# Kernel optimization log

Measured on AMD Instinct MI355X. Metric: run time of the kernel, lower is better.

Reference implementation:

```python
import jax, jax.numpy as jnp
from jax import lax

D_MODEL = 1024
BATCH = 32
SEQ = 256
DEPTH = 2
DEC_BATCH = 8
DEC_SEQ = 1024
PAST_LEN = 256

GRID_W = 64
Q_BLOCK = 128
CHUNK = 128
HEAD_DIM = 64
ATTN_W = D_MODEL // 2
N_HEADS = ATTN_W // HEAD_DIM
N_KV_HEADS = N_HEADS // 4
KV_W = N_KV_HEADS * HEAD_DIM
LRU_W = D_MODEL // 4
LRU_BLOCKS = 4
LRU_BW = LRU_W // LRU_BLOCKS
CONV_W = 4
RG_C = 8.0
MLP_W = D_MODEL // 4
MLP_GROUPS = 4
MLP_GW = MLP_W // MLP_GROUPS
MIX_W = ATTN_W + LRU_W + MLP_W
IN_W = ATTN_W + 2 * KV_W + 2 * LRU_W + 2 * MLP_W
SPLITS = (ATTN_W, ATTN_W + KV_W, ATTN_W + 2 * KV_W,
          ATTN_W + 2 * KV_W + LRU_W, ATTN_W + 2 * KV_W + 2 * LRU_W)
D_FF = 4 * D_MODEL
ROPE_THETA = 10000.0
ALPHA = (2 * DEPTH) ** 0.25
BETA = (8 * DEPTH) ** -0.25
EPS = 1e-6


def _layernorm(x, g, b):
    xf = x.astype(jnp.float32)
    mu = jnp.mean(xf, -1, keepdims=True)
    var = jnp.mean(jnp.square(xf - mu), -1, keepdims=True)
    return ((xf - mu) * lax.rsqrt(var + EPS) * g + b).astype(x.dtype)


def _rmsnorm(x, g):
    xf = x.astype(jnp.float32)
    return (xf * lax.rsqrt(jnp.mean(xf * xf, -1, keepdims=True) + EPS) * g).astype(x.dtype)


def _axial_rope(x):
    L = x.shape[1]
    rows = L // GRID_W
    pos_row = jnp.repeat(jnp.arange(rows), GRID_W).astype(jnp.float32)
    pos_col = jnp.tile(jnp.arange(GRID_W), rows).astype(jnp.float32)
    n_f = HEAD_DIM // 4
    inv = ROPE_THETA ** (-jnp.arange(n_f, dtype=jnp.float32) / n_f)
    ang = jnp.concatenate([pos_row[:, None] * inv, pos_col[:, None] * inv], -1)
    cos = jnp.cos(ang)[None, :, None, :]
    sin = jnp.sin(ang)[None, :, None, :]
    x1 = x[..., 0::2].astype(jnp.float32)
    x2 = x[..., 1::2].astype(jnp.float32)
    o = jnp.stack([x1 * cos - x2 * sin, x1 * sin + x2 * cos], -1)
    return o.reshape(x.shape).astype(x.dtype)


def _block_attention(q, k, v):
    B, Lq = q.shape[:2]
    G = N_HEADS // N_KV_HEADS
    nb = Lq // Q_BLOCK
    qb = q.reshape(B, nb, Q_BLOCK, N_KV_HEADS, G, HEAD_DIM).transpose(1, 0, 2, 3, 4, 5)
    scale = HEAD_DIM ** -0.5

    def one_block(qblk):
        s = jnp.einsum('bqkgd,btkd->bkgqt', qblk, k).astype(jnp.float32) * scale
        p = jax.nn.softmax(s, axis=-1).astype(v.dtype)
        return jnp.einsum('bkgqt,btkd->bqkgd', p, v)

    o = lax.map(one_block, qb)
    return o.transpose(1, 0, 2, 3, 4, 5).reshape(B, Lq, ATTN_W)


def _dwconv(x, w, b):
    L = x.shape[1]
    left = (CONV_W - 1) // 2
    right = CONV_W - 1 - left
    xp = jnp.pad(x, ((0, 0), (left, right), (0, 0)))
    return sum(xp[:, j:j + L] * w[j] for j in range(CONV_W)) + b


def _rglru_dir(x, wa, ba, wx, bx, lam, h0):
    B, L, _ = x.shape
    xb = x.reshape(B, L, LRU_BLOCKS, LRU_BW)
    r = jax.nn.sigmoid((jnp.einsum('blnc,ncd->blnd', xb, wa).reshape(B, L, LRU_W) + ba).astype(jnp.float32))
    i = jax.nn.sigmoid((jnp.einsum('blnc,ncd->blnd', xb, wx).reshape(B, L, LRU_W) + bx).astype(jnp.float32))
    log_a = -RG_C * jax.nn.softplus(-lam.astype(jnp.float32)) * r
    a = jnp.exp(log_a)
    u = jnp.sqrt(-jnp.expm1(2.0 * log_a)) * i * x.astype(jnp.float32)

    def combine(e1, e2):
        a1, b1 = e1
        a2, b2 = e2
        return a1 * a2, a2 * b1 + b2

    A, Bc = lax.associative_scan(combine, (a, u), axis=1)
    h = A * h0.astype(jnp.float32)[:, None, :] + Bc
    return h, h[:, -1]


def _rglru_bidir(x, lp, h0):
    hf, sf = _rglru_dir(x, lp['wa'][0], lp['ba'][0], lp['wx'][0], lp['bx'][0], lp['lam'][0], h0[:, 0])
    hb, sb = _rglru_dir(jnp.flip(x, 1), lp['wa'][1], lp['ba'][1], lp['wx'][1], lp['bx'][1],
                        lp['lam'][1], h0[:, 1])
    y = (hf + jnp.flip(hb, 1)).astype(x.dtype)
    return y, jnp.stack([sf, sb], 1).astype(x.dtype)


def _chunk_gmlp(zm, lp):
    z = jax.nn.gelu(zm)
    u, v = z[..., :MLP_W], z[..., MLP_W:]
    v = _layernorm(v, lp['mlp_g'], lp['mlp_b'])
    B, L, _ = v.shape
    vb = v.reshape(B, L // CHUNK, CHUNK, MLP_GROUPS, MLP_GW)
    s = jnp.einsum('gpq,bnqgc->bnpgc', lp['ws'], vb) + lp['bs'].T[None, None, :, :, None]
    return u * s.reshape(B, L, MLP_W)


def _mixer(h, lp, ctx):
    B, L, _ = h.shape
    z = h @ lp['w_in']
    q, k, v, xr, gr, zm = jnp.split(z, SPLITS, axis=-1)
    q = _rmsnorm(q.reshape(B, L, N_HEADS, HEAD_DIM), lp['q_g'])
    k = _rmsnorm(k.reshape(B, L, N_KV_HEADS, HEAD_DIM), lp['k_g'])
    v = v.reshape(B, L, N_KV_HEADS, HEAD_DIM)
    if ctx is None:
        attn = _block_attention(q, k, v)
        h0 = jnp.zeros((B, 2, LRU_W), h.dtype)
    else:
        ck, cv, cs = ctx
        keys = jnp.concatenate([ck, _axial_rope(k)], axis=1)
        vals = jnp.concatenate([cv, v], axis=1)
        attn = _block_attention(_axial_rope(q), keys, vals)
        h0 = cs
    xc = _dwconv(xr, lp['conv_w'], lp['conv_b'])
    y_lru, s_fin = _rglru_bidir(xc, lp, h0)
    y_lru = y_lru * jax.nn.gelu(gr)
    y_mlp = _chunk_gmlp(zm, lp)
    out = jnp.concatenate([attn, y_lru, y_mlp], axis=-1) @ lp['w_out']
    return out, k, v, s_fin


def _layer(x, mod, lp, ctx):
    sh1, sc1, g1, sh2, sc2, g2 = jnp.split(mod, 6, axis=-1)
    out, k, v, s = _mixer(x * (1 + sc1) + sh1, lp, ctx)
    x = _layernorm(ALPHA * x + g1 * out, lp['ln1_g'], lp['ln1_b'])
    hff = x * (1 + sc2) + sh2
    f = jnp.square(jax.nn.relu(hff @ lp['w_ff1'] + lp['b_ff1'])) @ lp['w_ff2'] + lp['b_ff2']
    x = _layernorm(ALPHA * x + g2 * f, lp['ln2_g'], lp['ln2_b'])
    return x, k, v, s


def setup_inputs(seed: int = 0) -> dict:
    key = jax.random.key(seed)
    ks = jax.random.split(key, 40)
    nrm = lambda i, shape, s: jax.random.normal(ks[i], shape, jnp.float32) * s
    a8 = jax.random.uniform(ks[20], (DEPTH, 2, LRU_W), jnp.float32, 0.9, 0.999)
    sig = a8 ** (1.0 / RG_C)
    lam = jnp.log(sig) - jnp.log1p(-sig)
    return {
        "x_prompt": nrm(0, (BATCH, SEQ, D_MODEL), 1.0),
        "x_sample": nrm(1, (DEC_BATCH, DEC_SEQ, D_MODEL), 1.0),
        "c": nrm(2, (DEC_BATCH, D_MODEL), 1.0),
        "cache_k": nrm(3, (DEC_BATCH, DEPTH, PAST_LEN, N_KV_HEADS, HEAD_DIM), 1.0),
        "cache_v": nrm(4, (DEC_BATCH, DEPTH, PAST_LEN, N_KV_HEADS, HEAD_DIM), 1.0),
        "state_lru": nrm(5, (DEC_BATCH, DEPTH, 2, LRU_W), 0.5),
        "c_ctx": nrm(6, (D_MODEL,), 1.0),
        "w_ada": nrm(7, (DEPTH, D_MODEL, 6 * D_MODEL), 0.5 * D_MODEL ** -0.5),
        "b_ada": nrm(8, (DEPTH, 6 * D_MODEL), 0.02),
        "w_in": nrm(9, (DEPTH, D_MODEL, IN_W), D_MODEL ** -0.5),
        "q_norm_g": 1.0 + nrm(10, (DEPTH, HEAD_DIM), 0.02),
        "k_norm_g": 1.0 + nrm(11, (DEPTH, HEAD_DIM), 0.02),
        "conv_w": nrm(12, (DEPTH, CONV_W, LRU_W), CONV_W ** -0.5),
        "conv_b": nrm(13, (DEPTH, LRU_W), 0.02),
        "lru_wa": nrm(14, (DEPTH, 2, LRU_BLOCKS, LRU_BW, LRU_BW), LRU_BW ** -0.5),
        "lru_ba": nrm(15, (DEPTH, 2, LRU_W), 0.02),
        "lru_wx": nrm(16, (DEPTH, 2, LRU_BLOCKS, LRU_BW, LRU_BW), LRU_BW ** -0.5),
        "lru_bx": nrm(17, (DEPTH, 2, LRU_W), 0.02),
        "lru_lam": lam,
        "mlp_norm_g": 1.0 + nrm(18, (DEPTH, MLP_W), 0.02),
        "mlp_norm_b": nrm(19, (DEPTH, MLP_W), 0.02),
        "mlp_ws": nrm(21, (DEPTH, MLP_GROUPS, CHUNK, CHUNK), 0.5 * CHUNK ** -0.5),
        "mlp_bs": 1.0 + nrm(22, (DEPTH, MLP_GROUPS, CHUNK), 0.02),
        "w_out": nrm(23, (DEPTH, MIX_W, D_MODEL), BETA * MIX_W ** -0.5),
        "ln1_g": 1.0 + nrm(24, (DEPTH, D_MODEL), 0.02),
        "ln1_b": nrm(25, (DEPTH, D_MODEL), 0.02),
        "w_ff1": nrm(26, (DEPTH, D_MODEL, D_FF), D_MODEL ** -0.5),
        "b_ff1": nrm(27, (DEPTH, D_FF), 0.02),
        "w_ff2": nrm(28, (DEPTH, D_FF, D_MODEL), BETA * D_FF ** -0.5),
        "b_ff2": nrm(29, (DEPTH, D_MODEL), 0.02),
        "ln2_g": 1.0 + nrm(30, (DEPTH, D_MODEL), 0.02),
        "ln2_b": nrm(31, (DEPTH, D_MODEL), 0.02),
    }


def reference(x_prompt, x_sample, c, cache_k, cache_v, state_lru, c_ctx, w_ada, b_ada, w_in,
              q_norm_g, k_norm_g, conv_w, conv_b, lru_wa, lru_ba, lru_wx, lru_bx, lru_lam,
              mlp_norm_g, mlp_norm_b, mlp_ws, mlp_bs, w_out, ln1_g, ln1_b, w_ff1, b_ff1,
              w_ff2, b_ff2, ln2_g, ln2_b):
    y_prompt = x_prompt
    y_sample = x_sample
    new_k, new_v, new_s = [], [], []
    for l in range(DEPTH):
        lp = dict(w_in=w_in[l], q_g=q_norm_g[l], k_g=k_norm_g[l], conv_w=conv_w[l], conv_b=conv_b[l],
                  wa=lru_wa[l], ba=lru_ba[l], wx=lru_wx[l], bx=lru_bx[l], lam=lru_lam[l],
                  mlp_g=mlp_norm_g[l], mlp_b=mlp_norm_b[l], ws=mlp_ws[l], bs=mlp_bs[l],
                  w_out=w_out[l], ln1_g=ln1_g[l], ln1_b=ln1_b[l], w_ff1=w_ff1[l], b_ff1=b_ff1[l],
                  w_ff2=w_ff2[l], b_ff2=b_ff2[l], ln2_g=ln2_g[l], ln2_b=ln2_b[l])
        mod_ctx = (jax.nn.silu(c_ctx) @ w_ada[l] + b_ada[l])[None, None, :]
        mod_lat = (jax.nn.silu(c) @ w_ada[l] + b_ada[l])[:, None, :]
        y_prompt, k_l, v_l, s_l = _layer(y_prompt, mod_ctx, lp, None)
        new_k.append(k_l)
        new_v.append(v_l)
        new_s.append(s_l)
        y_sample, _, _, _ = _layer(y_sample, mod_lat, lp,
                                   (cache_k[:, l], cache_v[:, l], state_lru[:, l]))
    new_cache_k = jnp.stack(new_k, axis=1)
    new_cache_v = jnp.stack(new_v, axis=1)
    new_state_lru = jnp.stack(new_s, axis=1)
    return (y_prompt, y_sample, new_cache_k, new_cache_v, new_state_lru)
```

## Files before the change

### kernel.hip

```cpp
#include <hip/hip_runtime.h>
#include <hip/hip_cooperative_groups.h>
#include <cstdio>
#include <cstdint>
namespace cg = cooperative_groups;

#ifndef MULTI_LAUNCH
#define MULTI_LAUNCH 0
#endif

typedef unsigned short bf16_t;
using bf16x8 = __attribute__((ext_vector_type(8))) short;
using f32x4 = __attribute__((ext_vector_type(4))) float;
#define DEV __device__ __forceinline__
#define VTID ((int)(threadIdx.x & 255))
#define VBID ((int)(blockIdx.x * 2 + (threadIdx.x >> 8)))
#define VNB ((int)(gridDim.x * 2))

constexpr int MT = 16384;
constexpr int NPHASE = 18;
constexpr size_t OFF_YK = 16777216, OFF_YV = OFF_YK + 2097152, OFF_ST = OFF_YV + 2097152;
constexpr float ALPHA = 1.41421356237f;
constexpr float QSCALE = 0.125f * 1.4426950408889634f;
constexpr int SMEM_BYTES = 131072;

struct Params {
  const float *x_prompt, *x_sample, *c, *cache_k, *cache_v, *state_lru, *c_ctx, *w_ada, *b_ada, *w_in,
      *q_g, *k_g, *conv_w, *conv_b, *lru_wa, *lru_ba, *lru_wx, *lru_bx, *lru_lam, *mlp_g, *mlp_b, *mlp_ws, *mlp_bs,
      *w_out, *ln1_g, *ln1_b, *w_ff1, *b_ff1, *w_ff2, *b_ff2, *ln2_g, *ln2_b;
  float* out;
  bf16_t *wt_in, *wt_out, *wt_ff1, *wt_ff2, *wt_lru;
  float *mod, *rope;
  bf16_t *abuf;
  bf16_t *zf;
  float *au;
  bf16_t *kb_lat, *vt_lat;
  bf16_t *kb_ctx, *vt_ctx;
  unsigned *bar;
};

union U8 { uint4 u; bf16x8 v; bf16_t h[8]; unsigned w[4]; };

DEV float bf2f(bf16_t h) { return __uint_as_float(((unsigned)h) << 16); }
DEV bf16_t f2bf(float f) { unsigned u = __float_as_uint(f); u += 0x7fffu + ((u >> 16) & 1u); return (bf16_t)(u >> 16); }
DEV unsigned pack2(float a, float b) { unsigned r; asm volatile("v_cvt_pk_bf16_f32 %0, %1, %2" : "=v"(r) : "v"(a), "v"(b)); return r; }
DEV float gelu_t(float x) { float y = 0.7978845608028654f * (x + 0.044715f * x * x * x); float t = 1.f - 2.f * __builtin_amdgcn_rcpf(1.f + __expf(2.f * y)); return 0.5f * x * (1.f + t); }
DEV float sigmoidf_(float x) { return __builtin_amdgcn_rcpf(1.f + __expf(-x)); }
DEV int cond_of(int m) { return m < 8192 ? 0 : 1 + ((m - 8192) >> 10); }
DEV f32x4 mfma16(bf16x8 a, bf16x8 b, f32x4 c) { return __builtin_amdgcn_mfma_f32_16x16x32_bf16(a, b, c, 0, 0, 0); }
DEV float wave_sum(float v) {
#pragma unroll
  for (int o = 32; o >= 1; o >>= 1) v += __shfl_xor(v, o);
  return v;
}

DEV void transpose_tile(const float* __restrict__ src, bf16_t* __restrict__ dst, int lds_, int ldd, char* smem) {
  float* T = (float*)smem;
  const int tid = VTID;
#pragma unroll
  for (int i = 0; i < 4; ++i) {
    int k = (tid >> 4) + 16 * i, n4 = (tid & 15) * 4;
    float4 v = *(const float4*)(src + (size_t)k * lds_ + n4);
    T[k * 65 + n4 + 0] = v.x; T[k * 65 + n4 + 1] = v.y; T[k * 65 + n4 + 2] = v.z; T[k * 65 + n4 + 3] = v.w;
  }
  __syncthreads();
#pragma unroll
  for (int i = 0; i < 2; ++i) {
    int n = (tid >> 3) + 32 * i, k8 = (tid & 7) * 8;
    U8 o;
#pragma unroll
    for (int j = 0; j < 4; ++j) o.w[j] = pack2(T[(k8 + 2 * j) * 65 + n], T[(k8 + 2 * j + 1) * 65 + n]);
// ... 47 lines not shown
        }
      __syncthreads();
      for (int idx = tid; idx < 576; idx += 256) {
        int c = idx >> 6, nn = idx & 63;
        float v = red[(0 * 9 + c) * 64 + nn] + red[(1 * 9 + c) * 64 + nn] + red[(2 * 9 + c) * 64 + nn] + red[(3 * 9 + c) * 64 + nn] +
                  p.b_ada[l * 6144 + n0 + nn];
        p.mod[((size_t)l * 9 + c) * 6144 + n0 + nn] = v;
      }
      __syncthreads();
    } else if (it >= NT0 && it < NT0 + 128) {
      const int j = it - NT0, tt = j & 3, kvh = (j >> 2) & 1, l = (j >> 3) & 1, b = j >> 4;
      transpose_tile(p.cache_v + ((size_t)(b * 2 + l) * 256 + tt * 64) * 128 + kvh * 64, p.vt_lat + ((size_t)((l * 8 + b) * 2 + kvh) * 64) * 1280 + tt * 64, 128, 1280, smem);
    } else if (it >= NT0 + 128 && it < NT0 + 192) {
      const int j = it - NT0 - 128;
#pragma unroll
      for (int i = 0; i < 4; ++i) {
        const int e = (j * 1024 + i * 256 + tid) * 8;
        const int d = e & 63, kvh = (e >> 6) & 1, t = (e >> 7) & 255, l = (e >> 15) & 1, b = e >> 16;
        const float4 a0 = *(const float4*)(p.cache_k + e), a1 = *(const float4*)(p.cache_k + e + 4);
        U8 o; o.w[0] = pack2(a0.x, a0.y); o.w[1] = pack2(a0.z, a0.w); o.w[2] = pack2(a1.x, a1.y); o.w[3] = pack2(a1.z, a1.w);
        *(uint4*)(p.kb_lat + ((size_t)((l * 8 + b) * 2 + kvh) * 1280 + t) * 64 + d) = o.u;
      }
    } else if (it >= NT0 + 192) {
      if (it == NT0 + 192)
      for (int idx = tid; idx < 1024; idx += 256) {
        int pp = idx >> 4, f = idx & 15;
        float inv = powf(10000.f, -(float)f / 16.f);
        float ang = (float)pp * inv;
        float nrev = rintf(ang * 0.15915494309189535f);
        float r = fmaf(-nrev, 6.28125f, ang);
        r = fmaf(-nrev, 0.0019353071795864769f, r);
        p.rope[idx * 2 + 0] = __cosf(r);
        p.rope[idx * 2 + 1] = __sinf(r);
      }
    } else {
      int t = it - 192;
      const int l = t / 2768, r = t % 2768;
      if (r < 448) transpose_w(p.w_in + (size_t)l * 1024 * 1792, p.wt_in + (size_t)l * 1792 * 1024, 1024, 1792, r / 28, r % 28, smem);
      else if (r < 704) { int i = r - 448; transpose_w(p.w_out + (size_t)l * 1024 * 1024, p.wt_out + (size_t)l * 1024 * 1024, 1024, 1024, i / 16, i % 16, smem); }
      else if (r < 1728) { int i = r - 704; transpose_w(p.w_ff1 + (size_t)l * 1024 * 4096, p.wt_ff1 + (size_t)l * 4096 * 1024, 1024, 4096, i / 64, i % 64, smem); }
      else if (r < 2752) { int i = r - 1728; transpose_w(p.w_ff2 + (size_t)l * 4096 * 1024, p.wt_ff2 + (size_t)l * 1024 * 4096, 4096, 1024, i / 16, i % 16, smem); }
      else {
        int idx = r - 2752;
        int dir = idx >> 3, blk = (idx >> 1) & 3, mat = idx & 1;
        const float* src = (mat == 0 ? p.lru_wa : p.lru_wx) + (size_t)(((l * 2 + dir) * 4 + blk)) * 4096;
        bf16_t* dst = p.wt_lru + (size_t)((((l * 2 + dir) * 4 + blk) * 2 + mat)) * 4096;
        transpose_tile(src, dst, 64, 64, smem);
      }
    }
  }
}

DEV void ln_mod_phase(const Params& p, int l, int mode) {
  const int lane = threadIdx.x & 63, w = threadIdx.x >> 6;
  const float* lg = nullptr; const float* lb = nullptr;
  if (mode == 1) { lg = p.ln2_g + (l - 1) * 1024; lb = p.ln2_b + (l - 1) * 1024; }
  else if (mode == 2) { lg = p.ln1_g + l * 1024; lb = p.ln1_b + l * 1024; }
  else if (mode == 3) { lg = p.ln2_g + l * 1024; lb = p.ln2_b + l * 1024; }
  const int shoff = (mode == 2) ? 3072 : 0;
  const int mstride = gridDim.x * 8;
  float4 nv[4];
  {
    const int m = blockIdx.x * 8 + w;
    const float* src = (mode == 0) ? ((m < 8192) ? p.x_prompt + (size_t)m * 1024 : p.x_sample + (size_t)(m - 8192) * 1024) : p.out + (size_t)m * 1024;
#pragma unroll
    for (int i = 0; i < 4; ++i) nv[i] = *(const float4*)(src + i * 256 + lane * 4);
  }
  for (int m = blockIdx.x * 8 + w; m < MT; m += mstride) {
    float4 v[4];
#pragma unroll
    for (int i = 0; i < 4; ++i) v[i] = nv[i];
    {
      const int mn = (m + mstride < MT) ? m + mstride : m;
      const float* src = (mode == 0) ? ((mn < 8192) ? p.x_prompt + (size_t)mn * 1024 : p.x_sample + (size_t)(mn - 8192) * 1024) : p.out + (size_t)mn * 1024;
#pragma unroll
      for (int i = 0; i < 4; ++i) nv[i] = *(const float4*)(src + i * 256 + lane * 4);
    }
    if (mode != 0) {
      float s = 0.f;
#pragma unroll
      for (int i = 0; i < 4; ++i) s += v[i].x + v[i].y + v[i].z + v[i].w;
      const float mean = wave_sum(s) * (1.f / 1024.f);
      float s2 = 0.f;
#pragma unroll
      for (int i = 0; i < 4; ++i) { float a = v[i].x - mean, b = v[i].y - mean, c = v[i].z - mean, d = v[i].w - mean; s2 += a * a + b * b + c * c + d * d; }
      const float rstd = rsqrtf(wave_sum(s2) * (1.f / 1024.f) + 1e-6f);
#pragma unroll
      for (int i = 0; i < 4; ++i) {
        float4 g = *(const float4*)(lg + i * 256 + lane * 4), b = *(const float4*)(lb + i * 256 + lane * 4);
        v[i].x = (v[i].x - mean) * rstd * g.x + b.x; v[i].y = (v[i].y - mean) * rstd * g.y + b.y;
        v[i].z = (v[i].z - mean) * rstd * g.z + b.z; v[i].w = (v[i].w - mean) * rstd * g.w + b.w;
        *(float4*)(p.out + (size_t)m * 1024 + i * 256 + lane * 4) = v[i];
      }
    }
    if (mode != 3) {
      const float* md = p.mod + ((size_t)l * 9 + cond_of(m)) * 6144 + shoff;
#pragma unroll
      for (int i = 0; i < 4; ++i) {
        float4 sh = *(const float4*)(md + i * 256 + lane * 4), sc = *(const float4*)(md + 1024 + i * 256 + lane * 4);
        uint2 o;
        o.x = pack2(v[i].x * (1.f + sc.x) + sh.x, v[i].y * (1.f + sc.y) + sh.y);
        o.y = pack2(v[i].z * (1.f + sc.z) + sh.z, v[i].w * (1.f + sc.w) + sh.w);
        *(uint2*)(p.abuf + (size_t)m * 1024 + i * 256 + lane * 4) = o;
      }
    }
  }
}

#define LAS3 __attribute__((address_space(3)))
namespace g8 {
constexpr int BM = 256, BK = 64, HALF = 128, HTB = HALF * BK * 2, NXCD = 8, WGM = 8;
DEV int lds_byte(int r, int c) { const int st = (r >> 4) * 2 + (c >> 5), rr = r & 15, cc = c & 31, ob = rr * 64 + cc * 2; return st * 1024 + (ob ^ (((ob >> 9) & 1) << 5)); }
DEV void stage_rc(int b, int& R, int& C) { const int st = b / 1024, sb = b % 1024, swz = sb ^ (((sb >> 9) & 1) << 5); R = (st >> 1) * 16 + swz / 64; C = (st & 1) * 32 + (swz % 64) / 2; }
DEV bool unit_of(int i, int nM, int nN, int& pm, int& pn) {
  const int nwg = nM * nN;
  const long L = (long)i * gridDim.x + blockIdx.x; if (L >= nwg) return false;
  int wgid = (int)L; { const int q = nwg / NXCD, r = nwg % NXCD, xcd = wgid % NXCD, off = wgid / NXCD; wgid = (xcd < r ? xcd * (q + 1) : r * (q + 1) + (xcd - r) * q) + off; }
  const int nig = WGM * nN, gid = wgid / nig, fm = gid * WGM, gsz = (nM - fm) < WGM ? (nM - fm) : WGM;
  pm = fm + ((wgid % nig) % gsz); pn = (wgid % nig) / gsz; return true;
}
}

template <int EPI>
DEV void gemm_epilogue(const Params& p, int l, f32x4 (&acc)[2][2][4][2], int pm, int pn, int wr, int wc, int fr, int fq) {
  const int brow = pm * 256, bcol = pn * 256;
  const float* md = p.mod + ((size_t)l * 9 + cond_of(brow)) * 6144;
#pragma unroll
  for (int bj = 0; bj < 2; ++bj)
#pragma unroll
    for (int n = 0; n < 2; ++n) {
      const int col = bcol + bj * 128 + wc * 32 + n * 16 + fq * 4;
      float4 gate = make_float4(0.f, 0.f, 0.f, 0.f), bias = make_float4(0.f, 0.f, 0.f, 0.f);
      if (EPI == 2) gate = *(const float4*)(md + 2048 + col);
      if (EPI == 3) bias = *(const float4*)(p.b_ff1 + l * 4096 + col);
      if (EPI == 4) { gate = *(const float4*)(md + 5120 + col); bias = *(const float4*)(p.b_ff2 + l * 1024 + col); }
#pragma unroll
      for (int ai = 0; ai < 2; ++ai)
#pragma unroll
        for (int m = 0; m < 4; ++m) {
          const int row = brow + ai * 128 + wr * 64 + m * 16 + fr;
          const f32x4 v = acc[ai][bj][m][n];
          if (EPI == 1) {
            uint2 o; o.x = pack2(v[0], v[1]); o.y = pack2(v[2], v[3]);
            *(uint2*)(p.zf + (size_t)row * 1792 + col) = o;
          } else if (EPI == 2) {
            const float* xs = (l == 0) ? ((row < 8192) ? p.x_prompt + (size_t)row * 1024 : p.x_sample + (size_t)(row - 8192) * 1024) : p.out + (size_t)row * 1024;
            const float4 x = *(const float4*)(xs + col);
            *(float4*)(p.out + (size_t)row * 1024 + col) = make_float4(ALPHA * x.x + gate.x * v[0], ALPHA * x.y + gate.y * v[1], ALPHA * x.z + gate.z * v[2], ALPHA * x.w + gate.w * v[3]);
          } else if (EPI == 3) {
            const float t0 = fmaxf(v[0] + bias.x, 0.f), t1 = fmaxf(v[1] + bias.y, 0.f), t2 = fmaxf(v[2] + bias.z, 0.f), t3 = fmaxf(v[3] + bias.w, 0.f);
            uint2 o; o.x = pack2(t0 * t0, t1 * t1); o.y = pack2(t2 * t2, t3 * t3);
            *(uint2*)(p.zf + (size_t)row * 4096 + col) = o;
          } else {
            float* xo = p.out + (size_t)row * 1024 + col;
            const float4 x = *(const float4*)xo;
            *(float4*)xo = make_float4(ALPHA * x.x + gate.x * (v[0] + bias.x), ALPHA * x.y + gate.y * (v[1] + bias.y), ALPHA * x.z + gate.z * (v[2] + bias.z), ALPHA * x.w + gate.w * (v[3] + bias.w));
          }
        }
    }
}

template <int EPI>
DEV void gemm_phase(const Params& p, int l, const bf16_t* Ag, const bf16_t* Btg, int N, int K, LAS3 unsigned char* lds) {
  using namespace g8;
  const int tid = threadIdx.x, wid = __builtin_amdgcn_readfirstlane(tid >> 6), lane = tid & 63, wr = wid >> 2, wc = wid & 3, fr = lane & 15, fq = lane >> 4;
  const int nt = K / BK, nM = MT / BM, nN = N / BM;
  unsigned voff[2];
#pragma unroll
  for (int i = 0; i < 2; ++i) { int R, C; stage_rc(tid * 16 + i * 8192, R, C); voff[i] = (unsigned)(R * K + C) * 2u; }
  const size_t kstep = (size_t)(BK * 2);
  const size_t hstep = (size_t)HALF * K * 2;
  const size_t tstep = 2 * hstep;
  const unsigned ldsw = (unsigned)wid * 1024u;
  const int aoff = lds_byte(wr * 64 + fr, fq * 8), boff = lds_byte(wc * 32 + fr, fq * 8);
#define PG8_SA(b, h) (((b) * 2 + (h)) * HTB)
#define PG8_SB(b, h) ((4 + (b) * 2 + (h)) * HTB)
#define PG8_STAGE(bufoff, gbase) do { _Pragma("unroll") for (int _i = 0; _i < 2; ++_i) \
    __builtin_amdgcn_global_load_lds((const unsigned*)((const char*)(gbase) + voff[_i]), (LAS3 unsigned*)(lds + (bufoff) + ldsw + _i * 8192), 16, 0, 0); } while (0)
#define PG8_LDA(dst, b, h) do { _Pragma("unroll") for (int m = 0; m < 4; ++m) _Pragma("unroll") for (int k = 0; k < 2; ++k) dst[m][k] = *(const LAS3 bf16x8*)(lds + PG8_SA(b, h) + aoff + m * 2048 + k * 1024); } while (0)
#define PG8_LDB(dst, b, h) do { _Pragma("unroll") for (int n = 0; n < 2; ++n) _Pragma("unroll") for (int k = 0; k < 2; ++k) dst[n][k] = *(const LAS3 bf16x8*)(lds + PG8_SB(b, h) + boff + n * 2048 + k * 1024); } while (0)
#define PG8_MMA(ai, bj, At_, Bt_) do { __builtin_amdgcn_s_setprio(1); _Pragma("unroll") for (int m = 0; m < 4; ++m) _Pragma("unroll") for (int n = 0; n < 2; ++n) _Pragma("unroll") for (int k = 0; k < 2; ++k) \
    acc[ai][bj][m][n] = __builtin_amdgcn_mfma_f32_16x16x32_bf16(Bt_[n][k], At_[m][k], acc[ai][bj][m][n], 0, 0, 0); __builtin_amdgcn_s_setprio(0); } while (0)
#define PG8_WAIT_V(n) asm volatile("s_waitcnt vmcnt(" #n ")" ::: "memory")
#define PG8_WAIT_L(n) asm volatile("s_waitcnt lgkmcnt(" #n ")" ::: "memory")
#define PG8_BAR __builtin_amdgcn_s_barrier()
#define PG8_SCHED __builtin_amdgcn_sched_barrier(0)
  int cpm, cpn, npm = 0, npn = 0, ui = 0;
  if (!unit_of(0, nM, nN, cpm, cpn)) return;
  f32x4 acc[2][2][4][2];
#pragma unroll
  for (int a = 0; a < 2; ++a)
// ... 5 lines not shown
        for (int n = 0; n < 2; ++n) acc[a][b][m][n] = (f32x4){0.f, 0.f, 0.f, 0.f};
  bf16x8 At[4][2], B0[2][2], B1[2][2];
  const char* cA = (const char*)Ag + (size_t)cpm * tstep; const char* cB = (const char*)Btg + (size_t)cpn * tstep;
  PG8_STAGE(PG8_SB(0, 0), cB); PG8_STAGE(PG8_SA(0, 0), cA); PG8_STAGE(PG8_SB(0, 1), cB + hstep); PG8_STAGE(PG8_SA(0, 1), cA + hstep);
  if (wr == 1) PG8_BAR;
  PG8_WAIT_V(4); PG8_BAR;
  PG8_STAGE(PG8_SB(1, 0), cB + kstep); PG8_STAGE(PG8_SA(1, 0), cA + kstep); PG8_STAGE(PG8_SB(1, 1), cB + hstep + kstep);
  PG8_WAIT_V(6); PG8_BAR;
  for (;;) {
    const bool has_next = unit_of(ui + 1, nM, nN, npm, npn);
    const char* nA = has_next ? (const char*)Ag + (size_t)npm * tstep : cA; const char* nB = has_next ? (const char*)Btg + (size_t)npn * tstep : cB;
    for (int t = 0; t < nt; t += 2) {
      const bool last = (t == nt - 2);
      const char* a1 = cA + (size_t)(t + 1) * kstep;
      const char* a2 = last ? nA : cA + (size_t)(t + 2) * kstep; const char* b2 = last ? nB : cB + (size_t)(t + 2) * kstep;
      const char* a3 = a2 + kstep; const char* b3 = b2 + kstep;
      PG8_LDB(B0, 0, 0); PG8_SCHED; PG8_LDA(At, 0, 0); PG8_STAGE(PG8_SA(1, 1), a1 + hstep);
      PG8_WAIT_L(8); PG8_BAR; PG8_WAIT_L(0); PG8_MMA(0, 0, At, B0); PG8_BAR; PG8_SCHED;
      PG8_LDB(B1, 0, 1); PG8_STAGE(PG8_SB(0, 0), b2);
      PG8_BAR; PG8_WAIT_L(0); PG8_MMA(0, 1, At, B1); PG8_BAR;
      PG8_LDA(At, 0, 1); PG8_STAGE(PG8_SA(0, 0), a2);
      PG8_BAR; PG8_WAIT_L(0); PG8_MMA(1, 0, At, B0); PG8_BAR; PG8_SCHED;
      PG8_STAGE(PG8_SB(0, 1), b2 + hstep);
      PG8_WAIT_V(6); PG8_BAR; PG8_MMA(1, 1, At, B1); PG8_BAR;
      PG8_LDB(B0, 1, 0); PG8_SCHED; PG8_LDA(At, 1, 0); PG8_STAGE(PG8_SA(0, 1), a2 + hstep);
      PG8_WAIT_L(8); PG8_BAR; PG8_WAIT_L(0); PG8_MMA(0, 0, At, B0); PG8_BAR; PG8_SCHED;
      PG8_LDB(B1, 1, 1); PG8_STAGE(PG8_SB(1, 0), b3);
      PG8_BAR; PG8_WAIT_L(0); PG8_MMA(0, 1, At, B1); PG8_BAR;
      PG8_LDA(At, 1, 1); PG8_STAGE(PG8_SA(1, 0), a3);
      PG8_BAR; PG8_WAIT_L(0); PG8_MMA(1, 0, At, B0); PG8_BAR; PG8_SCHED;
      PG8_STAGE(PG8_SB(1, 1), b3 + hstep);
      PG8_WAIT_V(6); PG8_BAR; PG8_MMA(1, 1, At, B1); PG8_BAR;
    }
    gemm_epilogue<EPI>(p, l, acc, cpm, cpn, wr, wc, fr, fq);
    if (!has_next) break;
#pragma unroll
    for (int a = 0; a < 2; ++a)
#pragma unroll
      for (int b = 0; b < 2; ++b)
#pragma unroll
        for (int m = 0; m < 4; ++m)
#pragma unroll
          for (int n = 0; n < 2; ++n) acc[a][b][m][n] = (f32x4){0.f, 0.f, 0.f, 0.f};
    cpm = npm; cpn = npn; cA = nA; cB = nB; ++ui;
  }
  PG8_WAIT_V(0);
  if (wr == 0) PG8_BAR;
  PG8_BAR;
#undef PG8_SA
#undef PG8_SB
#undef PG8_STAGE
#undef PG8_LDA
#undef PG8_LDB
#undef PG8_MMA
#undef PG8_WAIT_V
#undef PG8_WAIT_L
#undef PG8_BAR
#undef PG8_SCHED
}

DEV void rope8(float (&v)[8], int d0, int prow, int pcol, const float* __restrict__ rope) {
  const int pp = (d0 < 32) ? prow : pcol;
#pragma unroll
  for (int i = 0; i < 4; ++i) {
    const int f = ((d0 >> 1) + i) & 15;
    const float cs = rope[(pp * 16 + f) * 2], sn = rope[(pp * 16 + f) * 2 + 1];
    const float x1 = v[2 * i], x2 = v[2 * i + 1];
// ... 95 lines not shown
  const bool c1 = REV ? (q <= 2) : (q >= 1);
  const bool c2 = REV ? (q <= 1) : (q >= 2);
  const bool first = REV ? (q == 3) : (q == 0);
#pragma unroll
  for (int mi = 0; mi < 4; ++mi) {
    const int mt = REV ? 3 - mi : mi;
    float P = 1.f, H = 0.f, pl[4], hl[4];
#pragma unroll
    for (int ri = 0; ri < 4; ++ri) {
      const int r = REV ? 3 - ri : ri;
      H = a[mt][r] * H + u[mt][r]; P *= a[mt][r]; pl[r] = P; hl[r] = H;
    }
    float Pi = P, Hi = H;
    float Pp = __shfl(Pi, src1), Hp = __shfl(Hi, src1);
    if (c1) { Hi = Pi * Hp + Hi; Pi = Pi * Pp; }
    Pp = __shfl(Pi, src2); Hp = __shfl(Hi, src2);
    if (c2) { Hi = Pi * Hp + Hi; Pi = Pi * Pp; }
    float Pe = __shfl(Pi, src1), He = __shfl(Hi, src1);
    if (first) { Pe = 1.f; He = 0.f; }
    const float hin = Pe * C + He, pin = Pe * CP;
#pragma unroll
    for (int r = 0; r < 4; ++r) { u[mt][r] = pl[r] * hin + hl[r]; a[mt][r] = pl[r] * pin; }
    const float Pt = __shfl(Pi, srcT), Ht = __shfl(Hi, srcT);
    C = Pt * C + Ht; CP = Pt * CP;
  }
}

DEV void lru_gate_item(const Params& p, int l, int item, char* smem) {
  const int tid = VTID, lane = tid & 63, w = tid >> 6;
  const int tile = item >> 2, blk = item & 3;
  const int m0 = tile * 64;
  int ms, L;
  if (m0 < 8192) { ms = m0 & ~255; L = 256; } else { ms = 8192 + ((m0 - 8192) & ~1023); L = 1024; }
  float* xs = (float*)smem;
  float* xcf = xs + 67 * 64;
  bf16_t* xcb = (bf16_t*)(xcf + 64 * 64);
  for (int idx = tid; idx < 67 * 8; idx += 256) {
    const int rr = idx >> 3, cc = idx & 7;
    const int m = m0 - 1 + rr;
    float v[8];
    if (m >= ms && m < ms + L) {
      U8 u; u.u = *(const uint4*)(p.zf + (size_t)m * 1792 + 768 + blk * 64 + cc * 8);
#pragma unroll
      for (int j = 0; j < 8; ++j) v[j] = bf2f(u.h[j]);
    } else {
#pragma unroll
      for (int j = 0; j < 8; ++j) v[j] = 0.f;
    }
#pragma unroll
    for (int j = 0; j < 8; ++j) xs[rr * 64 + cc * 8 + j] = v[j];
  }
  __syncthreads();
  {
    const int ch = tid & 63, Cg = blk * 64 + ch;
    const float w0 = p.conv_w[(l * 4 + 0) * 256 + Cg], w1 = p.conv_w[(l * 4 + 1) * 256 + Cg], w2 = p.conv_w[(l * 4 + 2) * 256 + Cg],
                w3 = p.conv_w[(l * 4 + 3) * 256 + Cg], cb = p.conv_b[l * 256 + Cg];
#pragma unroll 4
    for (int tt = 0; tt < 16; ++tt) {
      const int t = (tid >> 6) * 16 + tt;
      const float v = cb + w0 * xs[t * 64 + ch] + w1 * xs[(t + 1) * 64 + ch] + w2 * xs[(t + 2) * 64 + ch] + w3 * xs[(t + 3) * 64 + ch];
      xcf[t * 64 + ch] = v; xcb[t * 72 + ch] = f2bf(v);
    }
  }
  __syncthreads();
  const int dir = w >> 1, half = w & 1, q = lane >> 4, c15 = lane & 15;
  const bf16_t* wt = p.wt_lru + (size_t)((((l * 2 + dir) * 4 + blk) * 2)) * 4096;
  bf16x8 bfr[2][2][2];
#pragma unroll
  for (int mat = 0; mat < 2; ++mat)
#pragma unroll
    for (int j = 0; j < 2; ++j)
#pragma unroll
      for (int s = 0; s < 2; ++s) bfr[mat][j][s] = *(const bf16x8*)(wt + mat * 4096 + (half * 32 + j * 16 + c15) * 64 + s * 32 + q * 8);
  f32x4 acc[2][4][2];
#pragma unroll
  for (int mat = 0; mat < 2; ++mat)
#pragma unroll
    for (int mt = 0; mt < 4; ++mt)
#pragma unroll
      for (int j = 0; j < 2; ++j) acc[mat][mt][j] = f32x4{0.f, 0.f, 0.f, 0.f};
#pragma unroll
  for (int mt = 0; mt < 4; ++mt)
#pragma unroll
    for (int s = 0; s < 2; ++s) {
      const bf16x8 af = *(const bf16x8*)(xcb + (mt * 16 + c15) * 72 + s * 32 + q * 8);
#pragma unroll
      for (int mat = 0; mat < 2; ++mat)
#pragma unroll
        for (int j = 0; j < 2; ++j) acc[mat][mt][j] = mfma16(af, bfr[mat][j][s], acc[mat][mt][j]);
    }
  float* PCp = p.au + (size_t)(dir * 2 + 0) * MT * 256;
  float* HLp = p.au + (size_t)(dir * 2 + 1) * MT * 256;
#pragma unroll
  for (int j = 0; j < 2; ++j) {
    const int ch = half * 32 + j * 16 + c15, Cg = blk * 64 + ch, pidx = (l * 2 + dir) * 256 + Cg;
    const float ba = p.lru_ba[pidx], bx = p.lru_bx[pidx], lam = p.lru_lam[pidx];
    const float xn = -lam;
    const float sp = fmaxf(xn, 0.f) + log1pf(expf(-fabsf(xn)));
    const float cdec = -8.f * sp;
    float a[4][4], u[4][4];
#pragma unroll
    for (int mt = 0; mt < 4; ++mt)
#pragma unroll
      for (int r = 0; r < 4; ++r) {
        const int t = mt * 16 + q * 4 + r;
        const float rg = sigmoidf_(acc[0][mt][j][r] + ba), ig = sigmoidf_(acc[1][mt][j][r] + bx);
        const float la = cdec * rg;
        a[mt][r] = __expf(la);
        u[mt][r] = sqrtf(-expm1f(2.f * la)) * ig * xcf[t * 64 + ch];
      }
    if (dir == 0) tile_scan<false>(a, u, lane); else tile_scan<true>(a, u, lane);
#pragma unroll
    for (int mt = 0; mt < 4; ++mt)
#pragma unroll
      for (int r = 0; r < 4; ++r) {
        const size_t m = m0 + mt * 16 + q * 4 + r;
        PCp[m * 256 + Cg] = a[mt][r]; HLp[m * 256 + Cg] = u[mt][r];
      }
  }
  __syncthreads();
}

DEV void attn_item(const Params& p, int l, int it, char* sm) {
  const int tid = threadIdx.x, lane = tid & 63, w = tid >> 6, q = lane >> 4, c15 = lane & 15;
  int h, ms, nkt, T; const bf16_t* Kg; const bf16_t* Vg;
  if (it < 512) {
    const int b = it >> 6, qb = it & 7; h = (it >> 3) & 7; ms = 8192 + b * 1024 + qb * 128; nkt = 10; T = 1280;
    Kg = p.kb_lat + (size_t)((l * 8 + b) * 2 + (h >> 2)) * 1280 * 64; Vg = p.vt_lat + (size_t)((l * 8 + b) * 2 + (h >> 2)) * 64 * 1280;
  } else {
    const int i2 = it - 512, b = i2 >> 4, qb = i2 & 1; h = (i2 >> 1) & 7; ms = b * 256 + qb * 128; nkt = 2; T = 256;
    Kg = p.kb_ctx + (size_t)(b * 2 + (h >> 2)) * 256 * 64; Vg = p.vt_ctx + (size_t)(b * 2 + (h >> 2)) * 64 * 256;
  }
  const int kc0 = tid, kc1 = tid + 512;
  const int vd0 = tid >> 4, vk = (tid & 15) * 8;
  const int vpos = ((tid & 15) >> 2) * 32 + 16 * (tid & 1) + 4 * ((tid & 3) >> 1);
  const bf16_t* vg0 = Vg + (size_t)vd0 * T + vk;
  const bf16_t* vg1 = Vg + (size_t)(vd0 + 32) * T + vk;
  uint4 rk0, rk1, rv0, rv1;
#define ATT_LOAD(kt) do { rk0 = *(const uint4*)(Kg + (size_t)(kt) * 8192 + kc0 * 8); rk1 = *(const uint4*)(Kg + (size_t)(kt) * 8192 + kc1 * 8); \
    rv0 = *(const uint4*)(vg0 + (kt) * 128); rv1 = *(const uint4*)(vg1 + (kt) * 128); } while (0)
#define ATT_STORE(buf) do { bf16_t* Ks_ = (bf16_t*)(sm + (buf) * 36864); bf16_t* Vs_ = Ks_ + 9216; \
    *(uint4*)(Ks_ + (kc0 >> 3) * 72 + (kc0 & 7) * 8) = rk0; *(uint4*)(Ks_ + (kc1 >> 3) * 72 + (kc1 & 7) * 8) = rk1; \
// ... 57 lines not shown
    U8 pb[4];
#pragma unroll
    for (int ks = 0; ks < 4; ++ks) {
      pb[ks].w[0] = pack2(s4[2 * ks][0], s4[2 * ks][1]); pb[ks].w[1] = pack2(s4[2 * ks][2], s4[2 * ks][3]);
      pb[ks].w[2] = pack2(s4[2 * ks + 1][0], s4[2 * ks + 1][1]); pb[ks].w[3] = pack2(s4[2 * ks + 1][2], s4[2 * ks + 1][3]);
    }
#pragma unroll
    for (int ks = 0; ks < 4; ++ks)
#pragma unroll
      for (int jn = 0; jn < 4; ++jn) o[jn] = mfma16(vf[jn][ks].v, pb[ks].v, o[jn]);
    if (kt + 1 < nkt) {
      ATT_STORE(cur ^ 1);
      if (kt + 2 < nkt) ATT_LOAD(kt + 2);
    }
    __syncthreads();
  }
#undef ATT_LOAD
#undef ATT_STORE
  float lt = lrow;
  lt += __shfl_xor(lt, 16); lt += __shfl_xor(lt, 32);
  const float inv = 1.f / lt;
  bf16_t* orow = p.abuf + (size_t)(mq + c15) * 1024 + h * 64 + q * 4;
#pragma unroll
  for (int jn = 0; jn < 4; ++jn) {
    uint2 ov; ov.x = pack2(o[jn][0] * inv, o[jn][1] * inv); ov.y = pack2(o[jn][2] * inv, o[jn][3] * inv);
    *(uint2*)(orow + jn * 16) = ov;
  }
}

DEV void gmlp_item(const Params& p, int l, int it, char* smem) {
  const int tid = VTID, lane = tid & 63, w = tid >> 6, q = lane >> 4, c15 = lane & 15;
  const int chunk = it >> 2, g = it & 3, m0 = chunk * 128;
  bf16_t* vt = (bf16_t*)smem;
#pragma unroll
  for (int i = 0; i < 4; ++i) {
    const int id = tid + 256 * i, qq = id >> 3, cc = id & 7;
    U8 v; v.u = *(const uint4*)(p.zf + (size_t)(m0 + qq) * 1792 + 1536 + g * 64 + cc * 8);
#pragma unroll
    for (int j = 0; j < 8; ++j) vt[(cc * 8 + j) * 136 + qq] = v.h[j];
  }
  __syncthreads();
  f32x4 acc[2][4];
#pragma unroll
  for (int i = 0; i < 2; ++i)
#pragma unroll
    for (int jn = 0; jn < 4; ++jn) acc[i][jn] = f32x4{0.f, 0.f, 0.f, 0.f};
  const float* wsg = p.mlp_ws + (size_t)(l * 4 + g) * 16384;
#pragma unroll
  for (int s = 0; s < 4; ++s) {
    U8 af[2];
#pragma unroll
    for (int i = 0; i < 2; ++i) {
      const float* ap = wsg + (w * 32 + i * 16 + c15) * 128 + s * 32 + q * 8;
      const float4 a0 = *(const float4*)ap, a1 = *(const float4*)(ap + 4);
      af[i].w[0] = pack2(a0.x, a0.y); af[i].w[1] = pack2(a0.z, a0.w); af[i].w[2] = pack2(a1.x, a1.y); af[i].w[3] = pack2(a1.z, a1.w);
    }
#pragma unroll
    for (int jn = 0; jn < 4; ++jn) {
      const bf16x8 bb = *(const bf16x8*)(vt + (jn * 16 + c15) * 136 + s * 32 + q * 8);
#pragma unroll
      for (int i = 0; i < 2; ++i) acc[i][jn] = mfma16(af[i].v, bb, acc[i][jn]);
    }
  }
#pragma unroll
  for (int i = 0; i < 2; ++i)
#pragma unroll
    for (int r = 0; r < 4; ++r) {
      const int pp = w * 32 + i * 16 + q * 4 + r;
      const size_t m = m0 + pp;
      const float bsv = p.mlp_bs[(l * 4 + g) * 128 + pp];
#pragma unroll
      for (int jn = 0; jn < 4; ++jn) {
        const int c = jn * 16 + c15;
        const float uu = bf2f(p.zf[m * 1792 + 1280 + g * 64 + c]);
        p.abuf[m * 1024 + 768 + g * 64 + c] = f2bf(uu * (acc[i][jn][r] + bsv));
      }
    }
  __syncthreads();
}

DEV void lru_apply_item(const Params& p, int l, int ti2) {
  const int C = VTID;
  const int ti = ti2 >> 1, th = (ti2 & 1) * 32;
  const int m0 = ti * 64;
  int ms, L, b; bool lat = m0 >= 8192;
  if (!lat) { ms = m0 & ~255; L = 256; b = m0 >> 8; } else { ms = 8192 + ((m0 - 8192) & ~1023); L = 1024; b = (m0 - 8192) >> 10; }
  const int k = (m0 - ms) >> 6, nt = L >> 6;
  const float* PCf = p.au; const float* HLf = p.au + (size_t)MT * 256;
  const float* PCb = p.au + (size_t)2 * MT * 256; const float* HLb = p.au + (size_t)3 * MT * 256;
  float cf = lat ? p.state_lru[((size_t)(b * 2 + l) * 2 + 0) * 256 + C] : 0.f;
  float cb = lat ? p.state_lru[((size_t)(b * 2 + l) * 2 + 1) * 256 + C] : 0.f;
  {
    float pc[15], hl[15];
#pragma unroll
    for (int i = 0; i < 15; ++i) {
      const bool act = i < k;
      const size_t e = (size_t)(ms + 64 * i + 63) * 256 + C;
      pc[i] = act ? PCf[e] : 1.f; hl[i] = act ? HLf[e] : 0.f;
    }
#pragma unroll
    for (int i = 0; i < 15; ++i) cf = pc[i] * cf + hl[i];
  }
  {
    float pc[15], hl[15];
#pragma unroll
    for (int i = 0; i < 15; ++i) {
      const int tix = nt - 1 - i;
      const bool act = tix > k;
      const size_t e = (size_t)(ms + 64 * tix) * 256 + C;
      pc[i] = act ? PCb[e] : 1.f; hl[i] = act ? HLb[e] : 0.f;
// ... 120 lines not shown
  extern __shared__ __attribute__((aligned(16))) char smem_raw[];
  char* smem = smem_raw + (threadIdx.x >> 8) * 65536;
  __shared__ uint4 xb_words;
  if (threadIdx.x == 0) xb_words = make_uint4(0u, 0u, 0u, 0u);
  __syncthreads();
  XcdBarrier xb = xcd_barrier_post(p.bar, (volatile LAS unsigned*)&xb_words);
  if (ph_hi > 1000) { cg::grid_group grid = cg::this_grid(); grid.sync(); }
  PH(0, phase0(p, smem))
  LAYER(0, 1)
  LAYER(1, 9)
  PH(17, ln_mod_phase(p, 1, 3))
}

extern "C" void kernel_launch(void* const* d_in, const int* in_sizes, int n_in, void* d_out, int out_size, void* d_ws, size_t ws_size,
                              hipStream_t stream) {
  static int grid_blocks = 0;
  if (!grid_blocks) {
    int dev = 0, cus = 0, per_cu = 0;
    hipGetDevice(&dev);
    hipDeviceGetAttribute(&cus, hipDeviceAttributeMultiprocessorCount, dev);
    hipFuncSetAttribute((const void*)mega_kernel, hipFuncAttributeMaxDynamicSharedMemorySize, SMEM_BYTES);
    hipOccupancyMaxActiveBlocksPerMultiprocessor(&per_cu, (const void*)mega_kernel, 512, SMEM_BYTES);
    if (per_cu < 1) per_cu = 1;
    if (per_cu > 1) per_cu = 1;
    grid_blocks = cus * per_cu;
  }
  Params p{};
  const float** pin = (const float**)&p;
  for (int i = 0; i < 32; ++i) pin[i] = (const float*)d_in[i];
  p.out = (float*)d_out;
  char* ws = (char*)d_ws;
  size_t off = 0;
  p.bar = (unsigned*)(ws + off); off += 16384;
  p.kb_lat = (bf16_t*)(ws + off); off += (size_t)2 * 8 * 2 * 1280 * 64 * 2;
  p.vt_lat = (bf16_t*)(ws + off); off += (size_t)2 * 8 * 2 * 1280 * 64 * 2;
  p.kb_ctx = (bf16_t*)(ws + off); off += (size_t)32 * 2 * 256 * 64 * 2;
  p.vt_ctx = (bf16_t*)(ws + off); off += (size_t)32 * 2 * 256 * 64 * 2;
  p.wt_in = (bf16_t*)(ws + off); off += (size_t)2 * 1792 * 1024 * 2;
  p.wt_out = (bf16_t*)(ws + off); off += (size_t)2 * 1024 * 1024 * 2;
  p.wt_ff1 = (bf16_t*)(ws + off); off += (size_t)2 * 4096 * 1024 * 2;
  p.wt_ff2 = (bf16_t*)(ws + off); off += (size_t)2 * 4096 * 1024 * 2;
  p.wt_lru = (bf16_t*)(ws + off); off += (size_t)64 * 4096 * 2;
  p.mod = (float*)(ws + off); off += (size_t)2 * 9 * 6144 * 4;
  p.rope = (float*)(ws + off); off += (size_t)2048 * 4;
  p.abuf = (bf16_t*)(ws + off); off += (size_t)MT * 1024 * 2;
  p.zf = (bf16_t*)(ws + off);
  p.au = (float*)(ws + off + (size_t)MT * 1792 * 2);
  off += (size_t)MT * 4096 * 2;
  if (off > ws_size) { fprintf(stderr, "workspace too small: need %zu have %zu\n", off, ws_size); return; }
  (void)hipMemsetAsync(p.bar, 0, XCD_BAR_WORDS * 4, stream);
#if MULTI_LAUNCH
  for (int ph = 0; ph < NPHASE; ++ph) {
    hipLaunchKernelGGL(mega_kernel, dim3(grid_blocks), dim3(512), SMEM_BYTES, stream, p, ph, ph + 1);
  }
#else
  int lo = 0, hi = NPHASE;
  void* args[] = {&p, &lo, &hi};
  hipError_t e = hipLaunchCooperativeKernel((void*)mega_kernel, dim3(grid_blocks), dim3(512), args, SMEM_BYTES, stream);
  if (e != hipSuccess) fprintf(stderr, "cooperative launch failed: %s (grid %d)\n", hipGetErrorString(e), grid_blocks);
#endif
}
```

Before: 1.434 ms.

## Defer LayerNorm application into residual GEMM epilogue and restructure LRU/gMLP loads

The row LayerNorm pass no longer writes the normalised activations back to the output buffer. It stores only per-row mean and rstd, and the next residual GEMM epilogue (w_out and ff2) applies the normalisation while it reads the residual, which saves a full fp32 write of the activations. It also precomputes the LRU decay constants once per launch, replaces expm1 with a polynomial or fast-exp approximation, and hoists weight loads earlier in the LRU and gMLP items. The gMLP position-mixing MFMA operand roles are swapped so the epilogue can do vectorised stores. The cost is extra per-element LayerNorm arithmetic in the GEMM epilogue and a small approximation change.

```diff
diff --git a/kernel.hip b/kernel.hip
--- a/kernel.hip
+++ b/kernel.hip
@@ -29,13 +29,14 @@
       *w_out, *ln1_g, *ln1_b, *w_ff1, *b_ff1, *w_ff2, *b_ff2, *ln2_g, *ln2_b;
   float* out;
   bf16_t *wt_in, *wt_out, *wt_ff1, *wt_ff2, *wt_lru;
-  float *mod, *rope;
+  float *mod, *rope, *cdec;
   bf16_t *abuf;
   bf16_t *zf;
   float *au;
   bf16_t *kb_lat, *vt_lat;
   bf16_t *kb_ctx, *vt_ctx;
   unsigned *bar;
+  float *rstat;
 };
 
 union U8 { uint4 u; bf16x8 v; bf16_t h[8]; unsigned w[4]; };
@@ -149,6 +150,11 @@
         r = fmaf(-nrev, 0.0019353071795864769f, r);
         p.rope[idx * 2 + 0] = __cosf(r);
         p.rope[idx * 2 + 1] = __sinf(r);
+      }
+      if (it == NT0 + 192)
+      for (int idx = tid; idx < 1024; idx += 256) {
+        const float xn = -p.lru_lam[idx];
+        p.cdec[idx] = -8.f * (fmaxf(xn, 0.f) + log1pf(expf(-fabsf(xn))));
       }
     } else {
       int t = it - 192;
@@ -207,8 +213,9 @@
         float4 g = *(const float4*)(lg + i * 256 + lane * 4), b = *(const float4*)(lb + i * 256 + lane * 4);
         v[i].x = (v[i].x - mean) * rstd * g.x + b.x; v[i].y = (v[i].y - mean) * rstd * g.y + b.y;
         v[i].z = (v[i].z - mean) * rstd * g.z + b.z; v[i].w = (v[i].w - mean) * rstd * g.w + b.w;
-        *(float4*)(p.out + (size_t)m * 1024 + i * 256 + lane * 4) = v[i];
-      }
+        if (mode == 3) *(float4*)(p.out + (size_t)m * 1024 + i * 256 + lane * 4) = v[i];
+      }
+      if (mode != 3 && lane == 0) *(float2*)(p.rstat + (size_t)m * 2) = make_float2(mean, rstd);
     }
     if (mode != 3) {
       const float* md = p.mod + ((size_t)l * 9 + cond_of(m)) * 6144 + shoff;
@@ -274,6 +281,47 @@
             *(float4*)xo = make_float4(ALPHA * x.x + gate.x * (v[0] + bias.x), ALPHA * x.y + gate.y * (v[1] + bias.y), ALPHA * x.z + gate.z * (v[2] + bias.z), ALPHA * x.w + gate.w * (v[3] + bias.w));
           }
         }
+    }
+}
+
+template <int EPI>
+DEV void gemm_epilogue_lnres(const Params& p, int l, f32x4 (&acc)[2][2][4][2], int pm, int pn, int wr, int wc, int fr, int fq) {
+  const int brow = pm * 256, bcol = pn * 256;
+  const float* md = p.mod + ((size_t)l * 9 + cond_of(brow)) * 6144;
+  float mean[2][4], rstd[2][4];
+  {
+    const unsigned so = (unsigned)(brow + wr * 64 + fr) * 2u;
+#pragma unroll
+    for (int ai = 0; ai < 2; ++ai)
+#pragma unroll
+      for (int m = 0; m < 4; ++m) { const float2 t = *(const float2*)(p.rstat + (so + (unsigned)((ai * 128 + m * 16) * 2))); mean[ai][m] = t.x; rstd[ai][m] = t.y; }
+  }
+  const float* lg = (EPI == 2) ? p.ln2_g + (l - 1) * 1024 : p.ln1_g + l * 1024;
+  const float* lb = (EPI == 2) ? p.ln2_b + (l - 1) * 1024 : p.ln1_b + l * 1024;
+  const unsigned co = (unsigned)(bcol + wc * 32 + fq * 4);
+  const unsigned ro = (unsigned)(brow + wr * 64 + fr) * 1024u + co;
+#pragma unroll
+  for (int bj = 0; bj < 2; ++bj)
+#pragma unroll
+    for (int n = 0; n < 2; ++n) {
+      unsigned col = co + (unsigned)(bj * 128 + n * 16), rb = ro + (unsigned)(bj * 128 + n * 16);
+      asm volatile("" : "+v"(col), "+v"(rb));
+      float4 gate, bias = make_float4(0.f, 0.f, 0.f, 0.f);
+      if (EPI == 2) gate = *(const float4*)(md + 2048 + col);
+      else { gate = *(const float4*)(md + 5120 + col); bias = *(const float4*)(p.b_ff2 + l * 1024 + col); }
+      const float4 g4 = *(const float4*)(lg + col), b4 = *(const float4*)(lb + col);
+#pragma unroll
+      for (int ai = 0; ai < 2; ++ai)
+#pragma unroll
+        for (int m = 0; m < 4; ++m) {
+          float* xo = p.out + (rb + (unsigned)((ai * 128 + m * 16) * 1024));
+          const float4 x = *(const float4*)xo;
+          const float mu = mean[ai][m], rr = rstd[ai][m];
+          const f32x4 v = acc[ai][bj][m][n];
+          const float x0 = (x.x - mu) * rr * g4.x + b4.x, x1 = (x.y - mu) * rr * g4.y + b4.y, x2 = (x.z - mu) * rr * g4.z + b4.z, x3 = (x.w - mu) * rr * g4.w + b4.w;
+          *(float4*)xo = make_float4(ALPHA * x0 + gate.x * (v[0] + bias.x), ALPHA * x1 + gate.y * (v[1] + bias.y), ALPHA * x2 + gate.z * (v[2] + bias.z), ALPHA * x3 + gate.w * (v[3] + bias.w));
+        }
+      __builtin_amdgcn_sched_barrier(0);
     }
 }
 
@@ -345,7 +393,8 @@
       PG8_STAGE(PG8_SB(1, 1), b3 + hstep);
       PG8_WAIT_V(6); PG8_BAR; PG8_MMA(1, 1, At, B1); PG8_BAR;
     }
-    gemm_epilogue<EPI>(p, l, acc, cpm, cpn, wr, wc, fr, fq);
+    if (EPI == 4 || (EPI == 2 && l > 0)) gemm_epilogue_lnres<EPI>(p, l, acc, cpm, cpn, wr, wc, fr, fq);
+    else gemm_epilogue<EPI>(p, l, acc, cpm, cpn, wr, wc, fr, fq);
     if (!has_next) break;
 #pragma unroll
     for (int a = 0; a < 2; ++a)
@@ -507,6 +556,15 @@
   const int m0 = tile * 64;
   int ms, L;
   if (m0 < 8192) { ms = m0 & ~255; L = 256; } else { ms = 8192 + ((m0 - 8192) & ~1023); L = 1024; }
+  const int dir = w >> 1, half = w & 1, q = lane >> 4, c15 = lane & 15;
+  const bf16_t* wt = p.wt_lru + (size_t)((((l * 2 + dir) * 4 + blk) * 2)) * 4096;
+  bf16x8 bfr[2][2][2];
+#pragma unroll
+  for (int mat = 0; mat < 2; ++mat)
+#pragma unroll
+    for (int j = 0; j < 2; ++j)
+#pragma unroll
+      for (int s = 0; s < 2; ++s) bfr[mat][j][s] = *(const bf16x8*)(wt + mat * 4096 + (half * 32 + j * 16 + c15) * 64 + s * 32 + q * 8);
   float* xs = (float*)smem;
   float* xcf = xs + 67 * 64;
   bf16_t* xcb = (bf16_t*)(xcf + 64 * 64);
@@ -538,15 +596,6 @@
     }
   }
   __syncthreads();
-  const int dir = w >> 1, half = w & 1, q = lane >> 4, c15 = lane & 15;
-  const bf16_t* wt = p.wt_lru + (size_t)((((l * 2 + dir) * 4 + blk) * 2)) * 4096;
-  bf16x8 bfr[2][2][2];
-#pragma unroll
-  for (int mat = 0; mat < 2; ++mat)
-#pragma unroll
-    for (int j = 0; j < 2; ++j)
-#pragma unroll
-      for (int s = 0; s < 2; ++s) bfr[mat][j][s] = *(const bf16x8*)(wt + mat * 4096 + (half * 32 + j * 16 + c15) * 64 + s * 32 + q * 8);
   f32x4 acc[2][4][2];
 #pragma unroll
   for (int mat = 0; mat < 2; ++mat)
@@ -569,10 +618,8 @@
 #pragma unroll
   for (int j = 0; j < 2; ++j) {
     const int ch = half * 32 + j * 16 + c15, Cg = blk * 64 + ch, pidx = (l * 2 + dir) * 256 + Cg;
-    const float ba = p.lru_ba[pidx], bx = p.lru_bx[pidx], lam = p.lru_lam[pidx];
-    const float xn = -lam;
-    const float sp = fmaxf(xn, 0.f) + log1pf(expf(-fabsf(xn)));
-    const float cdec = -8.f * sp;
+    const float ba = p.lru_ba[pidx], bx = p.lru_bx[pidx];
+    const float cdec = p.cdec[pidx];
     float a[4][4], u[4][4];
 #pragma unroll
     for (int mt = 0; mt < 4; ++mt)
@@ -582,7 +629,9 @@
         const float rg = sigmoidf_(acc[0][mt][j][r] + ba), ig = sigmoidf_(acc[1][mt][j][r] + bx);
         const float la = cdec * rg;
         a[mt][r] = __expf(la);
-        u[mt][r] = sqrtf(-expm1f(2.f * la)) * ig * xcf[t * 64 + ch];
+        const float x2 = 2.f * la;
+        const float em = (x2 < -0.25f) ? 1.f - __expf(x2) : -x2 * (1.f + x2 * (0.5f + x2 * (1.f / 6.f + x2 * (1.f / 24.f + x2 * (1.f / 120.f + x2 * (1.f / 720.f))))));
+        u[mt][r] = __builtin_amdgcn_sqrtf(em) * ig * xcf[t * 64 + ch];
       }
     if (dir == 0) tile_scan<false>(a, u, lane); else tile_scan<true>(a, u, lane);
 #pragma unroll
@@ -706,50 +755,59 @@
   const int tid = VTID, lane = tid & 63, w = tid >> 6, q = lane >> 4, c15 = lane & 15;
   const int chunk = it >> 2, g = it & 3, m0 = chunk * 128;
   bf16_t* vt = (bf16_t*)smem;
+  const float* wsg = p.mlp_ws + (size_t)(l * 4 + g) * 16384;
+  float4 wa[2][4][2];
+#pragma unroll
+  for (int nt = 0; nt < 2; ++nt)
+#pragma unroll
+    for (int s = 0; s < 4; ++s) {
+      const float* ap = wsg + ((2 * w + nt) * 16 + c15) * 128 + s * 32 + q * 8;
+      wa[nt][s][0] = *(const float4*)ap; wa[nt][s][1] = *(const float4*)(ap + 4);
+    }
+  uint4 vin[4];
+#pragma unroll
+  for (int i = 0; i < 4; ++i) { const int id = tid + 256 * i; vin[i] = *(const uint4*)(p.zf + (size_t)(m0 + (id >> 3)) * 1792 + 1536 + g * 64 + (id & 7) * 8); }
 #pragma unroll
   for (int i = 0; i < 4; ++i) {
     const int id = tid + 256 * i, qq = id >> 3, cc = id & 7;
-    U8 v; v.u = *(const uint4*)(p.zf + (size_t)(m0 + qq) * 1792 + 1536 + g * 64 + cc * 8);
+    U8 v; v.u = vin[i];
 #pragma unroll
     for (int j = 0; j < 8; ++j) vt[(cc * 8 + j) * 136 + qq] = v.h[j];
   }
   __syncthreads();
-  f32x4 acc[2][4];
-#pragma unroll
-  for (int i = 0; i < 2; ++i)
-#pragma unroll
-    for (int jn = 0; jn < 4; ++jn) acc[i][jn] = f32x4{0.f, 0.f, 0.f, 0.f};
-  const float* wsg = p.mlp_ws + (size_t)(l * 4 + g) * 16384;
+  f32x4 acc[4][2];
+#pragma unroll
+  for (int mt = 0; mt < 4; ++mt)
+#pragma unroll
+    for (int nt = 0; nt < 2; ++nt) acc[mt][nt] = f32x4{0.f, 0.f, 0.f, 0.f};
 #pragma unroll
   for (int s = 0; s < 4; ++s) {
-    U8 af[2];
-#pragma unroll
-    for (int i = 0; i < 2; ++i) {
-      const float* ap = wsg + (w * 32 + i * 16 + c15) * 128 + s * 32 + q * 8;
-      const float4 a0 = *(const float4*)ap, a1 = *(const float4*)(ap + 4);
-      af[i].w[0] = pack2(a0.x, a0.y); af[i].w[1] = pack2(a0.z, a0.w); af[i].w[2] = pack2(a1.x, a1.y); af[i].w[3] = pack2(a1.z, a1.w);
-    }
-#pragma unroll
-    for (int jn = 0; jn < 4; ++jn) {
-      const bf16x8 bb = *(const bf16x8*)(vt + (jn * 16 + c15) * 136 + s * 32 + q * 8);
-#pragma unroll
-      for (int i = 0; i < 2; ++i) acc[i][jn] = mfma16(af[i].v, bb, acc[i][jn]);
-    }
-  }
-#pragma unroll
-  for (int i = 0; i < 2; ++i)
-#pragma unroll
-    for (int r = 0; r < 4; ++r) {
-      const int pp = w * 32 + i * 16 + q * 4 + r;
-      const size_t m = m0 + pp;
-      const float bsv = p.mlp_bs[(l * 4 + g) * 128 + pp];
-#pragma unroll
-      for (int jn = 0; jn < 4; ++jn) {
-        const int c = jn * 16 + c15;
-        const float uu = bf2f(p.zf[m * 1792 + 1280 + g * 64 + c]);
-        p.abuf[m * 1024 + 768 + g * 64 + c] = f2bf(uu * (acc[i][jn][r] + bsv));
-      }
-    }
+    bf16x8 af[4];
+#pragma unroll
+    for (int mt = 0; mt < 4; ++mt) af[mt] = *(const bf16x8*)(vt + (mt * 16 + c15) * 136 + s * 32 + q * 8);
+#pragma unroll
+    for (int nt = 0; nt < 2; ++nt) {
+      U8 bb;
+      bb.w[0] = pack2(wa[nt][s][0].x, wa[nt][s][0].y); bb.w[1] = pack2(wa[nt][s][0].z, wa[nt][s][0].w);
+      bb.w[2] = pack2(wa[nt][s][1].x, wa[nt][s][1].y); bb.w[3] = pack2(wa[nt][s][1].z, wa[nt][s][1].w);
+#pragma unroll
+      for (int mt = 0; mt < 4; ++mt) acc[mt][nt] = mfma16(af[mt], bb.v, acc[mt][nt]);
+    }
+  }
+#pragma unroll
+  for (int nt = 0; nt < 2; ++nt) {
+    const int pp = (2 * w + nt) * 16 + c15;
+    const size_t m = m0 + pp;
+    const float bsv = p.mlp_bs[(l * 4 + g) * 128 + pp];
+#pragma unroll
+    for (int mt = 0; mt < 4; ++mt) {
+      const int c = mt * 16 + q * 4;
+      const uint2 uu = *(const uint2*)(p.zf + m * 1792 + 1280 + g * 64 + c);
+      const float u0 = __uint_as_float(uu.x << 16), u1 = __uint_as_float(uu.x & 0xffff0000u), u2 = __uint_as_float(uu.y << 16), u3 = __uint_as_float(uu.y & 0xffff0000u);
+      uint2 o; o.x = pack2(u0 * (acc[mt][nt][0] + bsv), u1 * (acc[mt][nt][1] + bsv)); o.y = pack2(u2 * (acc[mt][nt][2] + bsv), u3 * (acc[mt][nt][3] + bsv));
+      *(uint2*)(p.abuf + m * 1024 + 768 + g * 64 + c) = o;
+    }
+  }
   __syncthreads();
 }
 
@@ -936,6 +994,7 @@
   char* ws = (char*)d_ws;
   size_t off = 0;
   p.bar = (unsigned*)(ws + off); off += 16384;
+  p.rstat = (float*)(ws + off); off += (size_t)MT * 2 * 4;
   p.kb_lat = (bf16_t*)(ws + off); off += (size_t)2 * 8 * 2 * 1280 * 64 * 2;
   p.vt_lat = (bf16_t*)(ws + off); off += (size_t)2 * 8 * 2 * 1280 * 64 * 2;
   p.kb_ctx = (bf16_t*)(ws + off); off += (size_t)32 * 2 * 256 * 64 * 2;
@@ -947,6 +1006,7 @@
   p.wt_lru = (bf16_t*)(ws + off); off += (size_t)64 * 4096 * 2;
   p.mod = (float*)(ws + off); off += (size_t)2 * 9 * 6144 * 4;
   p.rope = (float*)(ws + off); off += (size_t)2048 * 4;
+  p.cdec = (float*)(ws + off); off += (size_t)1024 * 4;
   p.abuf = (bf16_t*)(ws + off); off += (size_t)MT * 1024 * 2;
   p.zf = (bf16_t*)(ws + off);
   p.au = (float*)(ws + off + (size_t)MT * 1792 * 2);
```

New measurement: 1.392 ms. 1.03x faster.
